# Kernel optimization log

Measured on AMD Instinct MI355X. Metric: run time of the kernel, lower is better.

The kernel has to match this reference:

```python
import math
import jax, jax.numpy as jnp
from jax import lax

D_MODEL = 1024
BATCH = 8
SEQ = 2048
DEPTH = 1
DEC_BATCH = 32
DEC_SEQ = 32
PAST_LEN = 4096

CHUNK = 64
Q_BLOCK = 128
D_INNER = 2 * D_MODEL
SSM_HEAD_DIM = 64
SSM_HEADS = D_INNER // SSM_HEAD_DIM
SSM_GROUPS = 8
HEADS_PER_GROUP = SSM_HEADS // SSM_GROUPS
SSM_STATE = 128
CONV_WIDTH = 4
CONV_DIM = D_INNER + 2 * SSM_GROUPS * SSM_STATE
MLA_HEADS = 16
QK_NOPE = 128
QK_ROPE = 64
V_HEAD = 128
Q_RANK = 512
KV_RANK = 512
ROPE_THETA = 10000.0
ATTN_SCALE = (QK_NOPE + QK_ROPE) ** -0.5
D_FF = 4 * D_MODEL
RMS_EPS = 1e-6
LN_EPS = 1e-5
ALPHA = (2 * DEPTH) ** 0.25
BETA = (8 * DEPTH) ** -0.25
IN_SPLITS = [2 * D_MODEL,
             2 * D_MODEL + D_INNER,
             2 * D_MODEL + D_INNER + CONV_DIM,
             2 * D_MODEL + D_INNER + CONV_DIM + SSM_HEADS,
             2 * D_MODEL + D_INNER + CONV_DIM + SSM_HEADS + Q_RANK]
IN_COLS = 2 * D_MODEL + D_INNER + CONV_DIM + SSM_HEADS + Q_RANK + KV_RANK + QK_ROPE


def _rmsnorm(t):
    tf = t.astype(jnp.float32)
    return (tf * lax.rsqrt(jnp.mean(tf * tf, axis=-1, keepdims=True) + RMS_EPS)).astype(t.dtype)


def _layernorm(t, g, b):
    tf = t.astype(jnp.float32)
    mu = jnp.mean(tf, axis=-1, keepdims=True)
    var = jnp.mean(jnp.square(tf - mu), axis=-1, keepdims=True)
    return ((tf - mu) * lax.rsqrt(var + LN_EPS)).astype(t.dtype) * g + b


def _rope(t, pos):
    inv = ROPE_THETA ** (-jnp.arange(0, QK_ROPE, 2, dtype=jnp.float32) / QK_ROPE)
    ang = pos.astype(jnp.float32)[:, None] * inv[None, :]
    cos = jnp.cos(ang)[None, :, None, :].astype(t.dtype)
    sin = jnp.sin(ang)[None, :, None, :].astype(t.dtype)
    t1, t2 = jnp.split(t, 2, axis=-1)
    return jnp.concatenate([t1 * cos - t2 * sin, t1 * sin + t2 * cos], axis=-1)


def _causal_conv(xbc, conv_state, conv_w, conv_b):
    L = xbc.shape[1]
    xp = jnp.concatenate([conv_state, xbc], axis=1)
    out = conv_b + sum(xp[:, k:k + L] * conv_w[k] for k in range(CONV_WIDTH))
    return jax.nn.silu(out), xp[:, L:]


def _ssd(xh, dt, a, bm, cm, s0, chunk):
    bsz, L = xh.shape[:2]
    nc = L // chunk

    def blocks(t):
        return jnp.moveaxis(t.reshape(bsz, nc, chunk, *t.shape[2:]), 1, 0)

    causal = jnp.tril(jnp.ones((chunk, chunk), dtype=bool))[None, :, :, None, None]

    def step(s, inp):
        xc, dtc, bc, cc = inp
        dtype = xc.dtype
        acum = jnp.cumsum((dtc * a).astype(jnp.float32), axis=1)
        seg = jnp.where(causal, acum[:, :, None] - acum[:, None, :], -jnp.inf)
        xdt = xc * dtc[..., None]
        cb = jnp.einsum('bign,bjgn->bijg', cc, bc)
        y = jnp.einsum('bijg,bijgr,bjgrp->bigrp', cb, jnp.exp(seg).astype(dtype), xdt)
        y = y + jnp.einsum('bign,bgrpn->bigrp', cc, s) * jnp.exp(acum).astype(dtype)[..., None]
        w_end = jnp.exp(acum[:, -1:] - acum).astype(dtype)
        s_new = (s * jnp.exp(acum[:, -1]).astype(dtype)[..., None, None]
                 + jnp.einsum('bjgr,bjgn,bjgrp->bgrpn', w_end, bc, xdt))
        return s_new.astype(s.dtype), y

    s_fin, ys = lax.scan(step, s0, (blocks(xh), blocks(dt), blocks(bm), blocks(cm)))
    return jnp.moveaxis(ys, 0, 1).reshape(xh.shape), s_fin


def _mla_attend(q_nope, q_pe, ckv, kpe, w_uk, w_uv, q_pos, k_pos):
    q_lat = jnp.einsum('bqhd,chd->bqhc', q_nope, w_uk)
    s = (jnp.einsum('bqhc,bkc->bhqk', q_lat, ckv)
         + jnp.einsum('bqhr,bkr->bhqk', q_pe, kpe)).astype(jnp.float32) * ATTN_SCALE
    mask = (k_pos[None, :] // CHUNK) <= (q_pos[:, None] // CHUNK)
    p = jax.nn.softmax(jnp.where(mask[None, None], s, -jnp.inf), axis=-1).astype(ckv.dtype)
    o_lat = jnp.einsum('bhqk,bkc->bqhc', p, ckv)
    return jnp.einsum('bqhc,chv->bqhv', o_lat, w_uv)


def _layer(x, pos0, lp, past):
    bsz, L, _ = x.shape
    dtype = x.dtype
    proj = x @ lp['w_in']
    gate_pre, z, xbc, dt_raw, q_a, kv_a = jnp.split(proj, IN_SPLITS, axis=-1)
    g_ssm, g_mla = jnp.split(jax.nn.sigmoid(gate_pre + lp['b_gate']), 2, axis=-1)
    pos = pos0 + jnp.arange(L, dtype=jnp.int32)

    if past is None:
        conv_state = jnp.zeros((bsz, CONV_WIDTH - 1, CONV_DIM), dtype)
        s0 = jnp.zeros((bsz, SSM_GROUPS, HEADS_PER_GROUP, SSM_HEAD_DIM, SSM_STATE), dtype)
        chunk = CHUNK
    else:
        conv_state = past['conv']
        s0 = past['ssm'].reshape(bsz, SSM_GROUPS, HEADS_PER_GROUP, SSM_HEAD_DIM, SSM_STATE)
        chunk = L
    xbc, conv_new = _causal_conv(xbc, conv_state, lp['conv_w'], lp['conv_b'])
    xs, bm, cm = jnp.split(xbc, [D_INNER, D_INNER + SSM_GROUPS * SSM_STATE], axis=-1)
    xh = xs.reshape(bsz, L, SSM_GROUPS, HEADS_PER_GROUP, SSM_HEAD_DIM)
    bm = bm.reshape(bsz, L, SSM_GROUPS, SSM_STATE)
    cm = cm.reshape(bsz, L, SSM_GROUPS, SSM_STATE)
    dt = jax.nn.softplus(dt_raw + lp['dt_bias']).reshape(bsz, L, SSM_GROUPS, HEADS_PER_GROUP)
    a = -jnp.exp(lp['a_log']).reshape(SSM_GROUPS, HEADS_PER_GROUP)
    yh, s_fin = _ssd(xh, dt, a, bm, cm, s0, chunk)
    yh = yh + xh * lp['d_skip'].reshape(SSM_GROUPS, HEADS_PER_GROUP, 1)
    yg = (yh.reshape(bsz, L, D_INNER) * jax.nn.silu(z)).reshape(bsz, L, SSM_GROUPS, D_INNER // SSM_GROUPS)
    yg = _rmsnorm(yg).reshape(bsz, L, D_INNER) * lp['ssm_norm_g']
    y_ssm = yg @ lp['w_ssm_proj']

    q = ((_rmsnorm(q_a) * lp['q_norm_g']) @ lp['w_q_b']).reshape(bsz, L, MLA_HEADS, QK_NOPE + QK_ROPE)
    q_nope, q_pe = jnp.split(q, [QK_NOPE], axis=-1)
    q_pe = _rope(q_pe, pos)
    ckv, kpe = jnp.split(kv_a, [KV_RANK], axis=-1)
    ckv = _rmsnorm(ckv) * lp['kv_norm_g']
    kpe = _rope(kpe[:, :, None, :], pos)[:, :, 0, :]
    if past is None:
        def block(i):
            q0 = i * Q_BLOCK
            return _mla_attend(lax.dynamic_slice_in_dim(q_nope, q0, Q_BLOCK, axis=1),
                               lax.dynamic_slice_in_dim(q_pe, q0, Q_BLOCK, axis=1),
                               ckv, kpe, lp['w_uk'], lp['w_uv'],
                               q0 + jnp.arange(Q_BLOCK, dtype=jnp.int32), pos)
        o = lax.map(block, jnp.arange(L // Q_BLOCK, dtype=jnp.int32))
        o = jnp.moveaxis(o, 0, 1).reshape(bsz, L, MLA_HEADS * V_HEAD)
    else:
        ckv_all = jnp.concatenate([past['ckv'], ckv], axis=1)
        kpe_all = jnp.concatenate([past['kpe'], kpe], axis=1)
        k_pos = jnp.arange(ckv_all.shape[1], dtype=jnp.int32)
        o = _mla_attend(q_nope, q_pe, ckv_all, kpe_all, lp['w_uk'], lp['w_uv'], pos, k_pos)
        o = o.reshape(bsz, L, MLA_HEADS * V_HEAD)
    y_mla = o @ lp['w_mla_proj']

    mix = (g_ssm * y_ssm + g_mla * y_mla) @ lp['w_out']
    h = _layernorm(ALPHA * x + mix, lp['ln1_g'], lp['ln1_b'])
    ff = jnp.square(jax.nn.relu(h @ lp['w_up'])) @ lp['w_down']
    y = _layernorm(ALPHA * h + ff, lp['ln2_g'], lp['ln2_b'])
    s_fin = s_fin.reshape(bsz, SSM_HEADS, SSM_HEAD_DIM, SSM_STATE)
    return y, ckv, kpe, s_fin, conv_new


def setup_inputs(seed: int = 0) -> dict:
    key = jax.random.key(seed)
    ks = jax.random.split(key, 32)
    f32 = jnp.float32
    nrm = lambda k, shape, s: jax.random.normal(k, shape, f32) * s
    dt0 = jnp.exp(jax.random.uniform(ks[8], (DEPTH, SSM_HEADS), f32) * (math.log(0.1) - math.log(0.001)) + math.log(0.001))
    return {
        'x_prompt': nrm(ks[0], (BATCH, SEQ, D_MODEL), 1.0),
        'x_sample': nrm(ks[1], (DEC_BATCH, DEC_SEQ, D_MODEL), 1.0),
        'cache_ckv': nrm(ks[2], (DEPTH, DEC_BATCH, PAST_LEN, KV_RANK), 1.0),
        'cache_kpe': nrm(ks[3], (DEPTH, DEC_BATCH, PAST_LEN, QK_ROPE), 1.0),
        'state_ssm': nrm(ks[4], (DEPTH, DEC_BATCH, SSM_HEADS, SSM_HEAD_DIM, SSM_STATE), 0.5),
        'state_conv': nrm(ks[5], (DEPTH, DEC_BATCH, CONV_WIDTH - 1, CONV_DIM), 1.0),
        'w_in': nrm(ks[6], (DEPTH, D_MODEL, IN_COLS), D_MODEL ** -0.5),
        'b_gate': nrm(ks[7], (DEPTH, 2 * D_MODEL), 0.02),
        'conv_w': nrm(ks[9], (DEPTH, CONV_WIDTH, CONV_DIM), CONV_WIDTH ** -0.5),
        'conv_b': nrm(ks[10], (DEPTH, CONV_DIM), 0.02),
        'dt_bias': dt0 + jnp.log(-jnp.expm1(-dt0)),
        'a_log': jnp.log(jax.random.uniform(ks[11], (DEPTH, SSM_HEADS), f32, 1.0, 16.0)),
        'd_skip': 1.0 + nrm(ks[12], (DEPTH, SSM_HEADS), 0.02),
        'ssm_norm_g': 1.0 + nrm(ks[13], (DEPTH, D_INNER), 0.02),
        'w_ssm_proj': nrm(ks[14], (DEPTH, D_INNER, D_MODEL), BETA * D_INNER ** -0.5),
        'q_norm_g': 1.0 + nrm(ks[15], (DEPTH, Q_RANK), 0.02),
        'w_q_b': nrm(ks[16], (DEPTH, Q_RANK, MLA_HEADS * (QK_NOPE + QK_ROPE)), Q_RANK ** -0.5),
        'kv_norm_g': 1.0 + nrm(ks[17], (DEPTH, KV_RANK), 0.02),
        'w_uk': nrm(ks[18], (DEPTH, KV_RANK, MLA_HEADS, QK_NOPE), KV_RANK ** -0.5),
        'w_uv': nrm(ks[19], (DEPTH, KV_RANK, MLA_HEADS, V_HEAD), BETA * KV_RANK ** -0.5),
        'w_mla_proj': nrm(ks[20], (DEPTH, MLA_HEADS * V_HEAD, D_MODEL), BETA * (MLA_HEADS * V_HEAD) ** -0.5),
        'w_out': nrm(ks[21], (DEPTH, D_MODEL, D_MODEL), BETA * D_MODEL ** -0.5),
        'ln1_g': 1.0 + nrm(ks[22], (DEPTH, D_MODEL), 0.02),
        'ln1_b': nrm(ks[23], (DEPTH, D_MODEL), 0.02),
        'w_up': nrm(ks[24], (DEPTH, D_MODEL, D_FF), BETA * D_MODEL ** -0.5),
        'w_down': nrm(ks[25], (DEPTH, D_FF, D_MODEL), BETA * D_FF ** -0.5),
        'ln2_g': 1.0 + nrm(ks[26], (DEPTH, D_MODEL), 0.02),
        'ln2_b': nrm(ks[27], (DEPTH, D_MODEL), 0.02),
    }


def reference(x_prompt, x_sample, cache_ckv, cache_kpe, state_ssm, state_conv,
              w_in, b_gate, conv_w, conv_b, dt_bias, a_log, d_skip, ssm_norm_g, w_ssm_proj,
              q_norm_g, w_q_b, kv_norm_g, w_uk, w_uv, w_mla_proj, w_out,
              ln1_g, ln1_b, w_up, w_down, ln2_g, ln2_b):
    yp, ys = x_prompt, x_sample
    st_p, st_s = [], []
    for i in range(DEPTH):
        lp = dict(w_in=w_in[i], b_gate=b_gate[i], conv_w=conv_w[i], conv_b=conv_b[i],
                  dt_bias=dt_bias[i], a_log=a_log[i], d_skip=d_skip[i], ssm_norm_g=ssm_norm_g[i],
                  w_ssm_proj=w_ssm_proj[i], q_norm_g=q_norm_g[i], w_q_b=w_q_b[i],
                  kv_norm_g=kv_norm_g[i], w_uk=w_uk[i], w_uv=w_uv[i], w_mla_proj=w_mla_proj[i],
# ... rest of the reference not shown
```

## Files before the change

kernel.hip:

```cpp
#include <hip/hip_runtime.h>
#include <cstdio>
#include <cstdint>

#ifndef MK_PER_PHASE
#define MK_PER_PHASE 0
#endif

#ifndef DIAG_REP
#define DIAG_REP 0
#endif
#ifndef DIAG_DUP_G1
#define DIAG_DUP_G1 1
#define DIAG_DUP_G2 1
#define DIAG_DUP_SSD 1
#define DIAG_DUP_ATT 0
#define DIAG_SMODE 0
#define DIAG_PMODE 0
#endif
#define NREP(k) (((DIAG_REP >> (k)) & 1) ? 2 : 1)
#define LAS __attribute__((address_space(3)))
#define GAS __attribute__((address_space(1)))
typedef unsigned short bf16_t;
typedef short bf16x8 __attribute__((ext_vector_type(8)));
typedef float f32x4 __attribute__((ext_vector_type(4)));
// ... 5 lines not shown
constexpr int MP = BATCH * SEQ, MS = DEC_BATCH * DEC_SEQ, M = MP + MS;
constexpr int D_INNER = 2048, NHEADS = 32, HDIM = 64, NGROUPS = 8, NSTATE = 128, CONV_DIM = 4096;
constexpr int MLA_H = 16, QK_NOPE = 128, QK_ROPE = 64, V_HEAD = 128, Q_RANK = 512, KV_RANK = 512, QHD = 192;
constexpr int D_FF = 4096, IN_COLS = 9312, NPROJ = 9472;
constexpr float RMS_EPS = 1e-6f, LN_EPS = 1e-5f;
constexpr float ALPHA = 1.189207115002721f;
constexpr int SMALL_LD = 1280;

constexpr size_t O_YP = 0, O_YS = 16777216, O_CKVP = 17825792, O_KPEP = 26214400, O_SSMP = 27262976, O_CONVP = 29360128,
                 O_CKVS = 29458432, O_KPES = 29982720, O_SSMS = 30048256, O_CONVS = 38436864;

constexpr size_t MiB = 1u << 20;
constexpr size_t WS_CTL = 0, CTL_ZERO_BYTES = 1 * MiB;
constexpr size_t WS_ROPE = 1 * MiB;
constexpr size_t WS_WIN = 2 * MiB, WS_WQ = 21 * MiB, WS_WUK = 24 * MiB, WS_WUV = 26 * MiB, WS_BQL = 28 * MiB, WS_WUKB = 32 * MiB,
                 WS_WQL = 35 * MiB, WS_WSSM = 43 * MiB, WS_WMLA = 47 * MiB, WS_WOUT = 51 * MiB, WS_WUP = 53 * MiB, WS_WDOWN = 61 * MiB;
constexpr size_t WS_XBC = 72 * MiB;
constexpr size_t WS_Z = 208 * MiB;
constexpr size_t WS_G = 276 * MiB;
constexpr size_t WS_SMALL = 344 * MiB;
constexpr size_t WS_KN = 344 * MiB, WS_V = 408 * MiB;
constexpr size_t WS_XB = 472 * MiB;
constexpr size_t WS_QAN = 472 * MiB, WS_CKVN = 489 * MiB;
constexpr size_t WS_Q = 506 * MiB;
constexpr size_t WS_U = 506 * MiB, WS_HB = 540 * MiB;
constexpr size_t WS_QLAT = 608 * MiB;
constexpr size_t WS_YZ = 624 * MiB;
constexpr size_t WS_O = 692 * MiB;
constexpr size_t WS_KPER = 760 * MiB, WS_DT = 763 * MiB, WS_SSQ = 766 * MiB;
constexpr size_t WS_CACHE = 769 * MiB;
constexpr int KVLEN = PAST + DEC_SEQ;
constexpr size_t WS_XACT = 692 * MiB;
constexpr size_t WS_BCACT = 916 * MiB;
constexpr size_t WS_END = 984 * MiB;
constexpr size_t WS_A1 = WS_XBC, WS_T1 = WS_Z, WS_V2 = WS_Z, WS_HF = WS_G;

constexpr int CW_BAR = 4096;
constexpr int CW_QUEUE = 16384;

constexpr int LDS_BYTES = 147456;
constexpr int LDSCTL_OFF = LDS_BYTES - 512, MISC_OFF = LDSCTL_OFF + 320;
constexpr int NWAVES = 8, NTHREADS = 512;

#define LDS_WAIT() asm volatile("s_waitcnt lgkmcnt(0)" ::: "memory")
#define VM_WAIT() asm volatile("s_waitcnt vmcnt(0)" ::: "memory")
__device__ __forceinline__ unsigned f2bf(float f) { unsigned u = __builtin_bit_cast(unsigned, f); return (u + 0x7fffu + ((u >> 16) & 1u)) >> 16; }
__device__ __forceinline__ unsigned pk2(float lo, float hi) { return f2bf(lo) | (f2bf(hi) << 16); }
__device__ __forceinline__ float bf2f(unsigned short b) { return __builtin_bit_cast(float, (unsigned)b << 16); }
__device__ __forceinline__ float bflo(unsigned w) { return __builtin_bit_cast(float, w << 16); }
__device__ __forceinline__ float bfhi(unsigned w) { return __builtin_bit_cast(float, w & 0xffff0000u); }
__device__ __forceinline__ float wave_sum(float v) {
#pragma unroll
    for (int o = 1; o < 64; o <<= 1) v += __shfl_xor(v, o);
    return v;
}
__device__ __forceinline__ float sigmoidf_(float x) { return __builtin_amdgcn_rcpf(1.f + __builtin_amdgcn_exp2f(-1.4426950408889634f * x)); }
__device__ __forceinline__ float siluf_(float x) { return x * __builtin_amdgcn_rcpf(1.f + __builtin_amdgcn_exp2f(-1.4426950408889634f * x)); }

namespace pg8 {
constexpr int BM = 256, BK = 64, HALF = 128, HTB = HALF * BK * 2, STAGE_BYTES = 8 * HTB;
__host__ __device__ __forceinline__ int lds_byte(int r, int c) { const int st = (r >> 4) * 2 + (c >> 5), rr = r & 15, cc = c & 31, ob = rr * 64 + cc * 2; return st * 1024 + (ob ^ (((ob >> 9) & 1) << 5)); }
__host__ __device__ __forceinline__ void stage_rc(int b, int& R, int& C) { const int st = b / 1024, sb = b % 1024, swz = sb ^ (((sb >> 9) & 1) << 5); R = (st >> 1) * 16 + swz / 64; C = (st & 1) * 32 + (swz % 64) / 2; }
__host__ __device__ __forceinline__ int perm32(int rho) { const int n = rho >> 4, i = rho & 15; return 8 * (i >> 2) + 4 * n + (i & 3); }

struct Unit { const char* a; const char* b; int pm, pn, seg; };

__device__ __forceinline__ unsigned cvt_pk_bf16(float lo, float hi) { unsigned r; asm volatile("v_cvt_pk_bf16_f32 %0, %1, %2" : "=v"(r) : "v"(lo), "v"(hi)); return r; }
// ... 229 lines not shown
    for (int i = gt; i < 20480; i += NGT) ((u32x4*)(ws + WS_WIN + (size_t)9312 * 1024 * 2))[i] = (u32x4){0u, 0u, 0u, 0u};
    {
        const f32x4* xp = (const f32x4*)args.in[0]; const f32x4* xs = (const f32x4*)args.in[1]; u32x4* xb = (u32x4*)(ws + WS_XB);
        const int n8p = MP * D_MODEL / 8, n8 = M * D_MODEL / 8;
        for (int i0 = gt; i0 < n8; i0 += 4 * NGT) {
            f32x4 a[4], b[4];
#pragma unroll
            for (int u = 0; u < 4; ++u) { const int i = i0 + u * NGT; const int ii = (i < n8) ? i : 0; const f32x4* src = (ii < n8p) ? xp + 2 * (size_t)ii : xs + 2 * (size_t)(ii - n8p); a[u] = src[0]; b[u] = src[1]; }
#pragma unroll
            for (int u = 0; u < 4; ++u) { const int i = i0 + u * NGT; if (i < n8) xb[i] = (u32x4){pk2(a[u].x, a[u].y), pk2(a[u].z, a[u].w), pk2(b[u].x, b[u].y), pk2(b[u].z, b[u].w)}; }
        }
    }
    {
        const f32x4* src = (const f32x4*)args.in[18]; u32x4* dst = (u32x4*)(ws + WS_WUKB);
        for (int i = gt; i < 512 * 2048 / 8; i += NGT) { const f32x4 a = src[2 * (size_t)i], b = src[2 * (size_t)i + 1]; dst[i] = (u32x4){pk2(a.x, a.y), pk2(a.z, a.w), pk2(b.x, b.y), pk2(b.z, b.w)}; }
        for (int i = gt; i < 64; i += NGT) dst[512 * 2048 / 8 + i] = (u32x4){0u, 0u, 0u, 0u};
    }
    {
        const float* wq = args.in[16]; u32x4* dst = (u32x4*)(ws + WS_BQL);
        for (int i = gt; i < 16 * 512 * 32; i += NGT) {
            const int d8 = i & 31, r = (i >> 5) & 511, h = i >> 14;
            u32x4 o = (u32x4){0u, 0u, 0u, 0u};
            if (d8 < 16) { const f32x4* s = (const f32x4*)(wq + (size_t)r * 3072 + h * 192 + d8 * 8); const f32x4 a = s[0], b = s[1]; o = (u32x4){pk2(a.x, a.y), pk2(a.z, a.w), pk2(b.x, b.y), pk2(b.z, b.w)}; }
            dst[i] = o;
        }
    }
    {
        float* ct = (float*)(ws + WS_ROPE); float* st = ct + 2080 * 32;
        for (int i = gt; i < 2080 * 32; i += NGT) {
            const int p = i >> 5, j = i & 31; const float pos = (float)(p < 2048 ? p : 4096 + (p - 2048));
            const float inv = powf(10000.0f, -(float)(2 * j) / 64.0f); const float ang = pos * inv;
            ct[i] = cosf(ang); st[i] = sinf(ang);
        }
    }
}

struct EpiStore {
    static constexpr bool PERM = true;
    bf16_t *b0, *b1, *b2, *b3; int l0, l1, l2, l3;
    __device__ __forceinline__ void operator()(const f32x4 (&acc)[2][2][4][2], const pg8::Unit& u, int wr, int wc, int fr, int fq) const {
        bf16_t* b = (u.seg == 0) ? b0 : (u.seg == 1) ? b1 : (u.seg == 2) ? b2 : b3;
        const int ld = (u.seg == 0) ? l0 : (u.seg == 1) ? l1 : (u.seg == 2) ? l2 : l3;
        bf16_t* p = b + (size_t)(u.pm * 256 + wr * 64 + fr) * ld + u.pn * 256 + wc * 32 + 8 * fq;
#pragma unroll
        for (int ai = 0; ai < 2; ++ai)
#pragma unroll
            for (int m = 0; m < 4; ++m) { bf16_t* rowp = p + (size_t)(ai * 128 + m * 16) * ld;
#pragma unroll
                for (int bj = 0; bj < 2; ++bj) { const f32x4 v0 = acc[ai][bj][m][0], v1 = acc[ai][bj][m][1];
                    *(u32x4*)(rowp + bj * 128) = (u32x4){pg8::cvt_pk_bf16(v0[0], v0[1]), pg8::cvt_pk_bf16(v0[2], v0[3]), pg8::cvt_pk_bf16(v1[0], v1[1]), pg8::cvt_pk_bf16(v1[2], v1[3])}; } }
    }
};

struct EpiProj {
    static constexpr bool PERM = true;
    unsigned char* ws; float* out;
    __device__ __forceinline__ void operator()(const f32x4 (&acc)[2][2][4][2], const pg8::Unit& u, int wr, int wc, int fr, int fq) const {
        const int row0 = u.pm * 256 + wr * 64 + fr, colt = wc * 32 + 8 * fq;
        if (u.pn < 32) {
            bf16_t* base; int ldc, c0;
            if (u.pn < 8) { base = (bf16_t*)(ws + WS_G); ldc = 2048; c0 = u.pn * 256; }
            else if (u.pn < 16) { base = (bf16_t*)(ws + WS_Z); ldc = 2048; c0 = (u.pn - 8) * 256; }
            else { base = (bf16_t*)(ws + WS_XBC); ldc = 4096; c0 = (u.pn - 16) * 256; }
#pragma unroll
            for (int ai = 0; ai < 2; ++ai)
#pragma unroll
// ... 535 lines not shown


struct MixOrder {
    const char *A0, *B0, *A1, *B1; int G, c;
    __device__ __forceinline__ bool next(int i, pg8::Unit& u) const {
        const int idx = (i >> 1) * G + c; if (idx >= (MP / 256) * 4) return false;
        u.pm = idx >> 2; u.pn = idx & 3; u.seg = i & 1;
        u.a = ((i & 1) ? A1 : A0) + (size_t)u.pm * 256 * 2048 * 2; u.b = ((i & 1) ? B1 : B0) + (size_t)u.pn * 256 * 2048 * 2; return true;
    }
};
struct EpiMix {
    static constexpr bool PERM = true;
    const bf16_t* gates; const float* bgate; float* t1; bf16_t* uo;
    __device__ __forceinline__ void operator()(const f32x4 (&acc)[2][2][4][2], const pg8::Unit& u, int wr, int wc, int fr, int fq) const {
        const int row0 = u.pm * 256 + wr * 64 + fr, col0 = u.pn * 256 + wc * 32 + 8 * fq, gofs = u.seg ? 1024 : 0;
#pragma unroll
        for (int bj = 0; bj < 2; ++bj) { const int col = col0 + bj * 128;
            const f32x4 bg0 = *(const f32x4*)(bgate + gofs + col), bg1 = *(const f32x4*)(bgate + gofs + col + 4);
#pragma unroll
            for (int ai = 0; ai < 2; ++ai)
#pragma unroll
                for (int m = 0; m < 4; ++m) { const size_t row = (size_t)(row0 + ai * 128 + m * 16);
                    const u32x4 gv = *(const u32x4*)(gates + row * 2048 + gofs + col);
                    const f32x4 a0 = acc[ai][bj][m][0], a1 = acc[ai][bj][m][1];
                    f32x4 r0, r1;
                    r0[0] = sigmoidf_(bflo(gv[0]) + bg0[0]) * a0[0]; r0[1] = sigmoidf_(bfhi(gv[0]) + bg0[1]) * a0[1]; r0[2] = sigmoidf_(bflo(gv[1]) + bg0[2]) * a0[2]; r0[3] = sigmoidf_(bfhi(gv[1]) + bg0[3]) * a0[3];
                    r1[0] = sigmoidf_(bflo(gv[2]) + bg1[0]) * a1[0]; r1[1] = sigmoidf_(bfhi(gv[2]) + bg1[1]) * a1[1]; r1[2] = sigmoidf_(bflo(gv[3]) + bg1[2]) * a1[2]; r1[3] = sigmoidf_(bfhi(gv[3]) + bg1[3]) * a1[3];
                    float* tp = t1 + row * 1024 + col;
                    if (u.seg == 0) { *(f32x4*)tp = r0; *(f32x4*)(tp + 4) = r1; }
                    else { const f32x4 p0 = *(const f32x4*)tp, p1 = *(const f32x4*)(tp + 4); r0 = r0 + p0; r1 = r1 + p1;
                        *(u32x4*)(uo + row * 1024 + col) = (u32x4){pg8::cvt_pk_bf16(r0[0], r0[1]), pg8::cvt_pk_bf16(r0[2], r0[3]), pg8::cvt_pk_bf16(r1[0], r1[1]), pg8::cvt_pk_bf16(r1[2], r1[3])}; } } }
    }
};
template <int MODE> struct EpiRes {
    static constexpr bool PERM = true;
    const float* res0; const float* res1; float* out;
    __device__ __forceinline__ void operator()(const f32x4 (&acc)[2][2][4][2], const pg8::Unit& u, int wr, int wc, int fr, int fq) const {
        const int row0 = u.pm * 256 + wr * 64 + fr, col0 = u.pn * 256 + wc * 32 + 8 * fq;
#pragma unroll
        for (int ai = 0; ai < 2; ++ai)
#pragma unroll
            for (int m = 0; m < 4; ++m) { const int row = row0 + ai * 128 + m * 16;
                const float* rp = (MODE == 0 && row >= MP) ? res1 + (size_t)(row - MP) * 1024 : res0 + (size_t)row * 1024;
#pragma unroll
                for (int bj = 0; bj < 2; ++bj) { const int col = col0 + bj * 128;
                    const f32x4 x0 = *(const f32x4*)(rp + col), x1 = *(const f32x4*)(rp + col + 4);
                    *(f32x4*)(out + (size_t)row * 1024 + col) = x0 * ALPHA + acc[ai][bj][m][0]; *(f32x4*)(out + (size_t)row * 1024 + col + 4) = x1 * ALPHA + acc[ai][bj][m][1]; } }
    }
};
struct EpiRelu2 {
    static constexpr bool PERM = true;
    bf16_t* out;
    __device__ __forceinline__ void operator()(const f32x4 (&acc)[2][2][4][2], const pg8::Unit& u, int wr, int wc, int fr, int fq) const {
        bf16_t* p = out + (size_t)(u.pm * 256 + wr * 64 + fr) * 4096 + u.pn * 256 + wc * 32 + 8 * fq;
#pragma unroll
        for (int ai = 0; ai < 2; ++ai)
#pragma unroll
            for (int m = 0; m < 4; ++m)
#pragma unroll
                for (int bj = 0; bj < 2; ++bj) { f32x4 v0 = acc[ai][bj][m][0], v1 = acc[ai][bj][m][1];
#pragma unroll
                    for (int e = 0; e < 4; ++e) { const float a = fmaxf(v0[e], 0.f), b = fmaxf(v1[e], 0.f); v0[e] = a * a; v1[e] = b * b; }
                    *(u32x4*)(p + (size_t)(ai * 128 + m * 16) * 4096 + bj * 128) = (u32x4){pg8::cvt_pk_bf16(v0[0], v0[1]), pg8::cvt_pk_bf16(v0[2], v0[3]), pg8::cvt_pk_bf16(v1[0], v1[1]), pg8::cvt_pk_bf16(v1[2], v1[3])}; }
    }
};
template <bool FINAL> __device__ __forceinline__ void ln_rows(Frame& F, const float* src, const float* gam, const float* bet, float* dstf, bf16_t* dstb) {
    const int gw = F.vcu * NWAVES + F.wave, NGW = F.G * NWAVES, lane = F.lane;
    f32x4 gg[4], bb[4];
#pragma unroll
    for (int j = 0; j < 4; ++j) { gg[j] = *(const f32x4*)(gam + 4 * lane + 256 * j); bb[j] = *(const f32x4*)(bet + 4 * lane + 256 * j); }
    for (int m = gw; m < M; m += NGW) {
        const float* r = src + (size_t)m * 1024; f32x4 v[4]; float s = 0.f;
#pragma unroll
        for (int j = 0; j < 4; ++j) { v[j] = *(const f32x4*)(r + 4 * lane + 256 * j); s += (v[j].x + v[j].y) + (v[j].z + v[j].w); }
        const float mean = wave_sum(s) * (1.f / 1024.f); float s2 = 0.f;
#pragma unroll
        for (int j = 0; j < 4; ++j) { v[j] = v[j] - mean; s2 += (v[j].x * v[j].x + v[j].y * v[j].y) + (v[j].z * v[j].z + v[j].w * v[j].w); }
        const float rstd = 1.f / sqrtf(wave_sum(s2) * (1.f / 1024.f) + LN_EPS);
        float* of = FINAL ? ((m < MP) ? F.out + O_YP + (size_t)m * 1024 : F.out + O_YS + (size_t)(m - MP) * 1024) : dstf + (size_t)m * 1024;
#pragma unroll
        for (int j = 0; j < 4; ++j) { const f32x4 o = v[j] * rstd * gg[j] + bb[j]; *(f32x4*)(of + 4 * lane + 256 * j) = o;
            if (!FINAL) *(u32x2*)(dstb + (size_t)m * 1024 + 4 * lane + 256 * j) = (u32x2){pk2(o.x, o.y), pk2(o.z, o.w)}; }
    }
}
__device__ __forceinline__ void yz_norm_item(Frame& F, const float* gain, int pm) {
    const int lane = F.lane; unsigned char* ws = F.ws;
    f32x4 g0[4], g1[4];
#pragma unroll
    for (int i = 0; i < 4; ++i) { const int ch = lane * 8 + 512 * i; g0[i] = *(const f32x4*)(gain + ch); g1[i] = *(const f32x4*)(gain + ch + 4); }
#pragma unroll 1
    for (int hb = 0; hb < 4; ++hb) {
        u32x4 v[2][4]; f32x4 q4[2][4];
#pragma unroll
        for (int r = 0; r < 2; ++r) { const size_t row = (size_t)pm * 64 + F.wave * 8 + hb * 2 + r; const bf16_t* p = (const bf16_t*)(ws + WS_YZ) + row * 2048; const float* sq = (const float*)(ws + WS_SSQ) + row * 32;
#pragma unroll
            for (int i = 0; i < 4; ++i) { const int ch = lane * 8 + 512 * i; v[r][i] = *(const u32x4*)(p + ch); q4[r][i] = *(const f32x4*)(sq + 4 * (ch >> 8)); } }
// ... 58 lines not shown
    unsigned* ctl = (unsigned*)(args.ws + WS_CTL);
    volatile LAS unsigned* MISC = (volatile LAS unsigned*)(F.lds + MISC_OFF);
    for (int u = F.tid; u < (LDS_BYTES - LDSCTL_OFF) / 4; u += NTHREADS) ((LAS unsigned*)(F.lds + LDSCTL_OFF))[u] = 0u;
    __syncthreads();
    XcdBarrier bar; bar.bar = ctl + CW_BAR; bar.x = 0; bar.st = nullptr;
#if !MK_PER_PHASE
    bar = xcd_barrier_post(ctl + CW_BAR, MISC + 8);
#define GRID_BAR() xcd_barrier(bar)
#else
#define GRID_BAR() do {} while (0)
#endif
    const int lo = args.ph_lo, hi = args.ph_hi;
#define IN(k) (lo <= (k) && (k) < hi)
#define BOTH(k) (IN(k) && IN((k) + 1))

    if (IN(0)) { for (int rep = 0; rep < NREP(0); ++rep) { p0_prologue(F, args); if (BOTH(0)) GRID_BAR(); } }
    if (IN(1)) {
        unsigned char* ws = args.ws;
        {
            pg8::SegOrder S; S.nseg = 1; S.G = F.G; S.c = (int)blockIdx.x; S.dup = 1;
            S.s[0] = pg8::Seg{(const char*)(ws + WS_XB), (const char*)(ws + WS_WIN), M / 256, NPROJ / 256, 0, (M / 256) * (NPROJ / 256), (size_t)256 * 1024 * 2, (size_t)256 * 1024 * 2};
            S.total = S.s[0].count; S.dup = DIAG_DUP_G1;
            EpiProj E{ws, args.out};
            pg8::gemm_phase<EpiProj, pg8::SegOrder>(F.lds, 1024, 1024, 1024, S, E);
        }
        {
            pg8::WqlOrder S{(const char*)(ws + WS_WUKB), (const char*)(ws + WS_BQL), F.G, (int)blockIdx.x};
            bf16_t* wq = (bf16_t*)(ws + WS_WQL); EpiStore E{wq, wq, wq, wq, 512, 512, 512, 512};
            pg8::gemm_phase<EpiStore, pg8::WqlOrder>(F.lds, 256, 2048, 256, S, E);
        }
        if (BOTH(1)) GRID_BAR();
    }
    if (IN(2)) { p1b_rows(F, args);
        for (int item = F.vcu; item < (M / 64) * 8; item += F.G) conv_item(F, args, item);
        if (BOTH(2)) GRID_BAR(); }
    if (IN(3)) {
        unsigned char* ws = args.ws;
        for (int item = F.vcu; item < 1280 + (DIAG_DUP_SSD == 2 ? 1280 : DIAG_DUP_SSD == 3 ? 256 : DIAG_DUP_SSD == 4 ? 1024 : 0); item += F.G) ssd_item(F, args, item < 1280 ? item : (DIAG_DUP_SSD == 4 ? item - 1024 : item - 1280));
        {
            pg8::SegOrder S; S.nseg = 4; S.G = F.G; S.c = (int)blockIdx.x; S.dup = DIAG_DUP_G2;
            const size_t pt = (size_t)256 * 512 * 2;
            S.s[0] = pg8::Seg{(const char*)(ws + WS_QAN), (const char*)(ws + WS_WQ), M / 256, 12, 0, (M / 256) * 12, pt, pt};
            S.s[1] = pg8::Seg{(const char*)(ws + WS_CKVN), (const char*)(ws + WS_WUK), MP / 256, 8, 816, 512, pt, pt};
            S.s[2] = pg8::Seg{(const char*)(ws + WS_CKVN), (const char*)(ws + WS_WUV), MP / 256, 8, 1328, 512, pt, pt};
            S.s[3] = pg8::Seg{(const char*)(ws + WS_QAN) + (size_t)MP * 512 * 2, (const char*)(ws + WS_WQL), MS / 256, 32, 1840, 128, pt, pt};
            S.total = 1968;
            EpiStore E{(bf16_t*)(ws + WS_Q), (bf16_t*)(ws + WS_KN), (bf16_t*)(ws + WS_V), (bf16_t*)(ws + WS_QLAT), 3072, 2048, 2048, 8192};
            pg8::gemm_phase<EpiStore, pg8::SegOrder>(F.lds, 512, 512, 512, S, E);
        }
        if (BOTH(3)) GRID_BAR();
    }
    if (IN(4)) for (int rep = 0; rep < NREP(4); ++rep) {
        constexpr int NNORM = M / 64;
        const int NITEMS = 128 + NNORM + 1024;
        bool pinned = (F.vcu & 1) == 0 && (F.vcu >> 1) < 128;
        for (;;) {
            __syncthreads();
            if (F.tid == 0) MISC[0] = pinned ? (unsigned)(F.vcu >> 1) : 128u + __hip_atomic_fetch_add(ctl + CW_QUEUE + 64 * rep, 1u, __ATOMIC_RELAXED, __HIP_MEMORY_SCOPE_AGENT);
            __syncthreads();
            pinned = false;
            const int item = (int)MISC[0];
            if (item >= NITEMS) break;
            if (item < 128) attn_sample_item<0>(F, item >> 2, item & 3);
            else if (item < 128 + NNORM) yz_norm_item(F, args.in[13], item - 128);
            else { const int j = item - 128 - NNORM, qb = 7 - (j >> 7), bh = j & 127; attn_prompt_unit<0>(F, bh >> 4, bh & 15, qb); }
        }
        if (BOTH(4)) GRID_BAR();
    }
    if (IN(5)) for (int rep = 0; rep < NREP(5); ++rep) {
        unsigned char* ws = args.ws;
        MixOrder S{(const char*)(ws + WS_YZ), (const char*)(ws + WS_WSSM), (const char*)(ws + WS_O), (const char*)(ws + WS_WMLA), F.G, (int)blockIdx.x};
        EpiMix E{(const bf16_t*)(ws + WS_G), args.in[7], (float*)(ws + WS_T1), (bf16_t*)(ws + WS_U)};
        pg8::gemm_phase<EpiMix, MixOrder>(F.lds, 2048, 2048, 2048, S, E);
        for (int tile = F.vcu; tile < 256; tile += F.G) {
            const int rt = tile >> 4, ctile = tile & 15, row = MP + rt * 64 + (F.tid >> 3), col = ctile * 64 + (F.tid & 7) * 8;
            const bf16_t* gp = (const bf16_t*)(ws + WS_G) + (size_t)row * 2048 + col; const float* bg = args.in[7] + col;
            float v[8], r1[8];
            sgemm_tile(F, (const bf16_t*)(ws + WS_YZ) + (size_t)(MP + rt * 64) * 2048, 2048, (const bf16_t*)(ws + WS_WSSM) + (size_t)(ctile * 64) * 2048, 2048, 2048, v);
            { const u32x4 gv = *(const u32x4*)gp;
#pragma unroll
              for (int e = 0; e < 8; ++e) { const float gg = (e & 1) ? bfhi(gv[e >> 1]) : bflo(gv[e >> 1]); r1[e] = sigmoidf_(gg + bg[e]) * v[e]; } }
            sgemm_tile(F, (const bf16_t*)(ws + WS_O) + (size_t)(MP + rt * 64) * 2048, 2048, (const bf16_t*)(ws + WS_WMLA) + (size_t)(ctile * 64) * 2048, 2048, 2048, v);
            { const u32x4 gv = *(const u32x4*)(gp + 1024);
#pragma unroll
              for (int e = 0; e < 8; ++e) { const float gg = (e & 1) ? bfhi(gv[e >> 1]) : bflo(gv[e >> 1]); r1[e] += sigmoidf_(gg + bg[1024 + e]) * v[e]; } }
            *(u32x4*)((bf16_t*)(ws + WS_U) + (size_t)row * 1024 + col) = (u32x4){pk2(r1[0], r1[1]), pk2(r1[2], r1[3]), pk2(r1[4], r1[5]), pk2(r1[6], r1[7])};
        }
        if (BOTH(5)) GRID_BAR();
    }
    if (IN(6)) for (int rep = 0; rep < NREP(6); ++rep) {
        unsigned char* ws = args.ws;
        pg8::SegOrder S; S.nseg = 1; S.G = F.G; S.c = (int)blockIdx.x; S.dup = 1;
        S.s[0] = pg8::Seg{(const char*)(ws + WS_U), (const char*)(ws + WS_WOUT), MP / 256, 4, 0, (MP / 256) * 4, (size_t)256 * 1024 * 2, (size_t)256 * 1024 * 2}; S.total = S.s[0].count;
        EpiRes<0> E{args.in[0], args.in[1], (float*)(ws + WS_HF)};
        pg8::gemm_phase<EpiRes<0>, pg8::SegOrder>(F.lds, 1024, 1024, 1024, S, E);
        for (int tile = F.vcu; tile < 256; tile += F.G) {
            const int rt = tile >> 4, ctile = tile & 15, row = MP + rt * 64 + (F.tid >> 3), col = ctile * 64 + (F.tid & 7) * 8;
            float v[8];
            sgemm_tile(F, (const bf16_t*)(ws + WS_U) + (size_t)(MP + rt * 64) * 1024, 1024, (const bf16_t*)(ws + WS_WOUT) + (size_t)(ctile * 64) * 1024, 1024, 1024, v);
            const float* xr = args.in[1] + (size_t)(row - MP) * 1024 + col; const f32x4 x0 = *(const f32x4*)xr, x1 = *(const f32x4*)(xr + 4);
            float* op = (float*)(ws + WS_HF) + (size_t)row * 1024 + col;
            *(f32x4*)op = (f32x4){x0[0] * ALPHA + v[0], x0[1] * ALPHA + v[1], x0[2] * ALPHA + v[2], x0[3] * ALPHA + v[3]};
            *(f32x4*)(op + 4) = (f32x4){x1[0] * ALPHA + v[4], x1[1] * ALPHA + v[5], x1[2] * ALPHA + v[6], x1[3] * ALPHA + v[7]};
        }
        if (BOTH(6)) GRID_BAR();
    }
    if (IN(7)) { ln_rows<false>(F, (const float*)(args.ws + WS_HF), args.in[22], args.in[23], (float*)(args.ws + WS_HF), (bf16_t*)(args.ws + WS_HB)); if (BOTH(7)) GRID_BAR(); }
    if (IN(8)) for (int rep = 0; rep < NREP(8); ++rep) {
        unsigned char* ws = args.ws;
        pg8::SegOrder S; S.nseg = 1; S.G = F.G; S.c = (int)blockIdx.x; S.dup = 1;
        S.s[0] = pg8::Seg{(const char*)(ws + WS_HB), (const char*)(ws + WS_WUP), M / 256, 16, 0, (M / 256) * 16, (size_t)256 * 1024 * 2, (size_t)256 * 1024 * 2}; S.total = S.s[0].count;
        EpiRelu2 E{(bf16_t*)(ws + WS_A1)};
        pg8::gemm_phase<EpiRelu2, pg8::SegOrder>(F.lds, 1024, 1024, 1024, S, E);
        if (BOTH(8)) GRID_BAR();
    }
    if (IN(9)) for (int rep = 0; rep < NREP(9); ++rep) {
        unsigned char* ws = args.ws;
        pg8::SegOrder S; S.nseg = 1; S.G = F.G; S.c = (int)blockIdx.x; S.dup = 1;
        S.s[0] = pg8::Seg{(const char*)(ws + WS_A1), (const char*)(ws + WS_WDOWN), MP / 256, 4, 0, (MP / 256) * 4, (size_t)256 * 4096 * 2, (size_t)256 * 4096 * 2}; S.total = S.s[0].count;
        EpiRes<1> E{(const float*)(ws + WS_HF), nullptr, (float*)(ws + WS_V2)};
        pg8::gemm_phase<EpiRes<1>, pg8::SegOrder>(F.lds, 4096, 4096, 4096, S, E);
        for (int tile = F.vcu; tile < 256; tile += F.G) {
            const int rt = tile >> 4, ctile = tile & 15, row = MP + rt * 64 + (F.tid >> 3), col = ctile * 64 + (F.tid & 7) * 8;
            float v[8];
            sgemm_tile(F, (const bf16_t*)(ws + WS_A1) + (size_t)(MP + rt * 64) * 4096, 4096, (const bf16_t*)(ws + WS_WDOWN) + (size_t)(ctile * 64) * 4096, 4096, 4096, v);
            const float* xr = (const float*)(ws + WS_HF) + (size_t)row * 1024 + col; const f32x4 x0 = *(const f32x4*)xr, x1 = *(const f32x4*)(xr + 4);
            float* op = (float*)(ws + WS_V2) + (size_t)row * 1024 + col;
            *(f32x4*)op = (f32x4){x0[0] * ALPHA + v[0], x0[1] * ALPHA + v[1], x0[2] * ALPHA + v[2], x0[3] * ALPHA + v[3]};
            *(f32x4*)(op + 4) = (f32x4){x1[0] * ALPHA + v[4], x1[1] * ALPHA + v[5], x1[2] * ALPHA + v[6], x1[3] * ALPHA + v[7]};
        }
        if (BOTH(9)) GRID_BAR();
    }
    if (IN(10)) { ln_rows<true>(F, (const float*)(args.ws + WS_V2), args.in[26], args.in[27], nullptr, nullptr); }
#undef IN
#undef BOTH
}

extern "C" void kernel_launch(void* const* d_in, const int* in_sizes, int n_in, void* d_out, int out_size, void* d_ws, size_t ws_size, hipStream_t stream) {
    static int grid = 0;
    if (grid == 0) {
        int dev = 0, cus = 0;
        if (hipGetDevice(&dev) != hipSuccess || hipDeviceGetAttribute(&cus, hipDeviceAttributeMultiprocessorCount, dev) != hipSuccess) { fprintf(stderr, "kernel_launch: device query failed\n"); grid = -1; return; }
        if (hipFuncSetAttribute((const void*)fwd_kernel, hipFuncAttributeMaxDynamicSharedMemorySize, LDS_BYTES) != hipSuccess) { fprintf(stderr, "kernel_launch: hipFuncSetAttribute failed\n"); grid = -1; return; }
        int per_cu = 0;
        (void)hipOccupancyMaxActiveBlocksPerMultiprocessor(&per_cu, (const void*)fwd_kernel, NTHREADS, LDS_BYTES);
        (void)hipGetLastError();
        if (ws_size < WS_END) { fprintf(stderr, "kernel_launch: workspace too small (%zu < %zu)\n", ws_size, (size_t)WS_END); grid = -1; return; }
        grid = cus;
    }
    if (grid < 0) return;
    (void)hipMemsetAsync((char*)d_ws + WS_CTL, 0, CTL_ZERO_BYTES, stream);
    Args a{};
    for (int i = 0; i < 28; ++i) a.in[i] = (const float*)d_in[i];
    a.out = (float*)d_out; a.ws = (unsigned char*)d_ws;
#if MK_PER_PHASE
    for (int p = 0; p < N_PHASES; ++p) { a.ph_lo = p; a.ph_hi = p + 1; hipLaunchKernelGGL(fwd_kernel, dim3(grid), dim3(NTHREADS), LDS_BYTES, stream, a); }
#else
    a.ph_lo = 0; a.ph_hi = N_PHASES; hipLaunchKernelGGL(fwd_kernel, dim3(grid), dim3(NTHREADS), LDS_BYTES, stream, a);
#endif
}
```

Measured before the change: 1.890 ms.

## Fold LN1 into out-projection and up-projection epilogues, removing the LN1 pass

Removes the standalone LN1 row pass and its grid barrier. The out-projection epilogue now writes the residual sum, a gamma-scaled bf16 copy for the up GEMM, and per-row sum and sum-of-squares accumulated by atomics. The up-projection epilogue applies the normalisation algebraically using precomputed column sums of gamma·W_up and beta·W_up. The down-projection epilogue recomputes h from the stored stats. In exchange it adds atomics, a one-pass variance formula that loses some precision, and normalisation happening after the bf16 matmul.

```diff
diff --git a/kernel.hip b/kernel.hip
--- a/kernel.hip
+++ b/kernel.hip
@@ -61,7 +61,10 @@
 constexpr int KVLEN = PAST + DEC_SEQ;
 constexpr size_t WS_XACT = 692 * MiB;
 constexpr size_t WS_BCACT = 916 * MiB;
-constexpr size_t WS_END = 984 * MiB;
+constexpr size_t WS_GWP = 984 * MiB;
+constexpr size_t WS_GW = 985 * MiB;
+constexpr size_t WS_ST = 986 * MiB;
+constexpr size_t WS_END = 987 * MiB;
 constexpr size_t WS_A1 = WS_XBC, WS_T1 = WS_Z, WS_V2 = WS_Z, WS_HF = WS_G;
 
 constexpr int CW_BAR = 4096;
@@ -357,6 +360,13 @@
             const float inv = powf(10000.0f, -(float)(2 * j) / 64.0f); const float ang = pos * inv;
             ct[i] = cosf(ang); st[i] = sinf(ang);
         }
+    }
+    {
+        const float* wup = args.in[24]; const float* g1 = args.in[22]; const float* b1 = args.in[23]; float* part = (float*)(ws + WS_GWP);
+        for (int i = gt; i < 32 * 4096; i += NGT) { const int n = i & 4095, ks = i >> 12; float sg = 0.f, sb = 0.f;
+#pragma unroll 8
+            for (int k = 0; k < 32; ++k) { const float wv_ = wup[(size_t)(ks * 32 + k) * 4096 + n]; sg += g1[ks * 32 + k] * wv_; sb += b1[ks * 32 + k] * wv_; }
+            part[(ks * 2) * 4096 + n] = sg; part[(ks * 2 + 1) * 4096 + n] = sb; }
     }
 }
 
@@ -958,36 +968,69 @@
                         *(u32x4*)(uo + row * 1024 + col) = (u32x4){pg8::cvt_pk_bf16(r0[0], r0[1]), pg8::cvt_pk_bf16(r0[2], r0[3]), pg8::cvt_pk_bf16(r1[0], r1[1]), pg8::cvt_pk_bf16(r1[2], r1[3])}; } } }
     }
 };
-template <int MODE> struct EpiRes {
+struct EpiV1 {
     static constexpr bool PERM = true;
-    const float* res0; const float* res1; float* out;
+    const float* xin; const float* g1; float* v1o; bf16_t* ao; float* st;
     __device__ __forceinline__ void operator()(const f32x4 (&acc)[2][2][4][2], const pg8::Unit& u, int wr, int wc, int fr, int fq) const {
         const int row0 = u.pm * 256 + wr * 64 + fr, col0 = u.pn * 256 + wc * 32 + 8 * fq;
+        f32x4 gA[2][2];
+#pragma unroll
+        for (int bj = 0; bj < 2; ++bj) { gA[bj][0] = *(const f32x4*)(g1 + col0 + bj * 128); gA[bj][1] = *(const f32x4*)(g1 + col0 + bj * 128 + 4); }
 #pragma unroll
         for (int ai = 0; ai < 2; ++ai)
 #pragma unroll
-            for (int m = 0; m < 4; ++m) { const int row = row0 + ai * 128 + m * 16;
-                const float* rp = (MODE == 0 && row >= MP) ? res1 + (size_t)(row - MP) * 1024 : res0 + (size_t)row * 1024;
+            for (int m = 0; m < 4; ++m) { const int row = row0 + ai * 128 + m * 16; const float* rp = xin + (size_t)row * 1024; float s1 = 0.f, s2 = 0.f;
 #pragma unroll
                 for (int bj = 0; bj < 2; ++bj) { const int col = col0 + bj * 128;
                     const f32x4 x0 = *(const f32x4*)(rp + col), x1 = *(const f32x4*)(rp + col + 4);
-                    *(f32x4*)(out + (size_t)row * 1024 + col) = x0 * ALPHA + acc[ai][bj][m][0]; *(f32x4*)(out + (size_t)row * 1024 + col + 4) = x1 * ALPHA + acc[ai][bj][m][1]; } }
+                    const f32x4 a = x0 * ALPHA + acc[ai][bj][m][0], b = x1 * ALPHA + acc[ai][bj][m][1];
+                    *(f32x4*)(v1o + (size_t)row * 1024 + col) = a; *(f32x4*)(v1o + (size_t)row * 1024 + col + 4) = b;
+                    s1 += ((a[0] + a[1]) + (a[2] + a[3])) + ((b[0] + b[1]) + (b[2] + b[3]));
+                    s2 += ((a[0] * a[0] + a[1] * a[1]) + (a[2] * a[2] + a[3] * a[3])) + ((b[0] * b[0] + b[1] * b[1]) + (b[2] * b[2] + b[3] * b[3]));
+                    const f32x4 ga = a * gA[bj][0], gb = b * gA[bj][1];
+                    *(u32x4*)(ao + (size_t)row * 1024 + col) = (u32x4){pg8::cvt_pk_bf16(ga[0], ga[1]), pg8::cvt_pk_bf16(ga[2], ga[3]), pg8::cvt_pk_bf16(gb[0], gb[1]), pg8::cvt_pk_bf16(gb[2], gb[3])}; }
+                s1 += __shfl_xor(s1, 16); s1 += __shfl_xor(s1, 32); s2 += __shfl_xor(s2, 16); s2 += __shfl_xor(s2, 32);
+                if (fq == 0) { atomicAdd(st + 2 * (size_t)row, s1); atomicAdd(st + 2 * (size_t)row + 1, s2); } }
+    }
+};
+struct EpiV2 {
+    static constexpr bool PERM = true;
+    const float* v1i; const float* st; const float* g1; const float* b1; float* out;
+    __device__ __forceinline__ void operator()(const f32x4 (&acc)[2][2][4][2], const pg8::Unit& u, int wr, int wc, int fr, int fq) const {
+        const int row0 = u.pm * 256 + wr * 64 + fr, col0 = u.pn * 256 + wc * 32 + 8 * fq;
+        f32x4 gA[2][2], bA[2][2];
+#pragma unroll
+        for (int bj = 0; bj < 2; ++bj) { gA[bj][0] = *(const f32x4*)(g1 + col0 + bj * 128) * ALPHA; gA[bj][1] = *(const f32x4*)(g1 + col0 + bj * 128 + 4) * ALPHA; bA[bj][0] = *(const f32x4*)(b1 + col0 + bj * 128) * ALPHA; bA[bj][1] = *(const f32x4*)(b1 + col0 + bj * 128 + 4) * ALPHA; }
+#pragma unroll
+        for (int ai = 0; ai < 2; ++ai)
+#pragma unroll
+            for (int m = 0; m < 4; ++m) { const int row = row0 + ai * 128 + m * 16; const float* rp = v1i + (size_t)row * 1024;
+                const f32x2 ss = *(const f32x2*)(st + 2 * (size_t)row); const float mu = ss.x * (1.f / 1024.f), rs = 1.0f / sqrtf(ss.y * (1.f / 1024.f) - mu * mu + LN_EPS);
+#pragma unroll
+                for (int bj = 0; bj < 2; ++bj) { const int col = col0 + bj * 128;
+                    const f32x4 x0 = (*(const f32x4*)(rp + col) - mu) * rs, x1 = (*(const f32x4*)(rp + col + 4) - mu) * rs;
+                    *(f32x4*)(out + (size_t)row * 1024 + col) = x0 * gA[bj][0] + bA[bj][0] + acc[ai][bj][m][0]; *(f32x4*)(out + (size_t)row * 1024 + col + 4) = x1 * gA[bj][1] + bA[bj][1] + acc[ai][bj][m][1]; } }
     }
 };
 struct EpiRelu2 {
     static constexpr bool PERM = true;
-    bf16_t* out;
+    bf16_t* out; const float* st; const float* gw;
     __device__ __forceinline__ void operator()(const f32x4 (&acc)[2][2][4][2], const pg8::Unit& u, int wr, int wc, int fr, int fq) const {
-        bf16_t* p = out + (size_t)(u.pm * 256 + wr * 64 + fr) * 4096 + u.pn * 256 + wc * 32 + 8 * fq;
+        const int row0 = u.pm * 256 + wr * 64 + fr, col0 = u.pn * 256 + wc * 32 + 8 * fq;
+        bf16_t* p = out + (size_t)row0 * 4096 + col0;
+        f32x4 gA[2][2], bA[2][2];
+#pragma unroll
+        for (int bj = 0; bj < 2; ++bj) { gA[bj][0] = *(const f32x4*)(gw + col0 + bj * 128); gA[bj][1] = *(const f32x4*)(gw + col0 + bj * 128 + 4); bA[bj][0] = *(const f32x4*)(gw + 4096 + col0 + bj * 128); bA[bj][1] = *(const f32x4*)(gw + 4096 + col0 + bj * 128 + 4); }
 #pragma unroll
         for (int ai = 0; ai < 2; ++ai)
 #pragma unroll
-            for (int m = 0; m < 4; ++m)
-#pragma unroll
-                for (int bj = 0; bj < 2; ++bj) { f32x4 v0 = acc[ai][bj][m][0], v1 = acc[ai][bj][m][1];
+            for (int m = 0; m < 4; ++m) { const int row = row0 + ai * 128 + m * 16;
+                const f32x2 ss = *(const f32x2*)(st + 2 * (size_t)row); const float mu = ss.x * (1.f / 1024.f), rs = 1.0f / sqrtf(ss.y * (1.f / 1024.f) - mu * mu + LN_EPS), rm = rs * mu;
+#pragma unroll
+                for (int bj = 0; bj < 2; ++bj) { f32x4 v0 = acc[ai][bj][m][0] * rs - gA[bj][0] * rm + bA[bj][0], v1 = acc[ai][bj][m][1] * rs - gA[bj][1] * rm + bA[bj][1];
 #pragma unroll
                     for (int e = 0; e < 4; ++e) { const float a = fmaxf(v0[e], 0.f), b = fmaxf(v1[e], 0.f); v0[e] = a * a; v1[e] = b * b; }
-                    *(u32x4*)(p + (size_t)(ai * 128 + m * 16) * 4096 + bj * 128) = (u32x4){pg8::cvt_pk_bf16(v0[0], v0[1]), pg8::cvt_pk_bf16(v0[2], v0[3]), pg8::cvt_pk_bf16(v1[0], v1[1]), pg8::cvt_pk_bf16(v1[2], v1[3])}; }
+                    *(u32x4*)(p + (size_t)(ai * 128 + m * 16) * 4096 + bj * 128) = (u32x4){pg8::cvt_pk_bf16(v0[0], v0[1]), pg8::cvt_pk_bf16(v0[2], v0[3]), pg8::cvt_pk_bf16(v1[0], v1[1]), pg8::cvt_pk_bf16(v1[2], v1[3])}; } }
     }
 };
 template <bool FINAL> __device__ __forceinline__ void ln_rows(Frame& F, const float* src, const float* gam, const float* bet, float* dstf, bf16_t* dstb) {
@@ -1112,6 +1155,14 @@
         if (BOTH(1)) GRID_BAR();
     }
     if (IN(2)) { p1b_rows(F, args);
+        {
+            const int gt = F.vcu * NTHREADS + F.tid, NGT = F.G * NTHREADS; const float* part = (const float*)(args.ws + WS_GWP); float* gwv = (float*)(args.ws + WS_GW); float* stz = (float*)(args.ws + WS_ST);
+            for (int i = gt; i < 2 * 4096; i += NGT) { const int n = i & 4095, wh = i >> 12; float a = 0.f;
+#pragma unroll 8
+                for (int ks = 0; ks < 32; ++ks) a += part[(ks * 2 + wh) * 4096 + n];
+                gwv[i] = a; }
+            for (int i = gt; i < M * 2; i += NGT) stz[i] = 0.f;
+        }
         for (int item = F.vcu; item < (M / 64) * 8; item += F.G) conv_item(F, args, item);
         if (BOTH(2)) GRID_BAR(); }
     if (IN(3)) {
@@ -1172,25 +1223,31 @@
         unsigned char* ws = args.ws;
         pg8::SegOrder S; S.nseg = 1; S.G = F.G; S.c = (int)blockIdx.x; S.dup = 1;
         S.s[0] = pg8::Seg{(const char*)(ws + WS_U), (const char*)(ws + WS_WOUT), MP / 256, 4, 0, (MP / 256) * 4, (size_t)256 * 1024 * 2, (size_t)256 * 1024 * 2}; S.total = S.s[0].count;
-        EpiRes<0> E{args.in[0], args.in[1], (float*)(ws + WS_HF)};
-        pg8::gemm_phase<EpiRes<0>, pg8::SegOrder>(F.lds, 1024, 1024, 1024, S, E);
+        EpiV1 E{args.in[0], args.in[22], (float*)(ws + WS_HF), (bf16_t*)(ws + WS_HB), (float*)(ws + WS_ST)};
+        pg8::gemm_phase<EpiV1, pg8::SegOrder>(F.lds, 1024, 1024, 1024, S, E);
         for (int tile = F.vcu; tile < 256; tile += F.G) {
             const int rt = tile >> 4, ctile = tile & 15, row = MP + rt * 64 + (F.tid >> 3), col = ctile * 64 + (F.tid & 7) * 8;
             float v[8];
             sgemm_tile(F, (const bf16_t*)(ws + WS_U) + (size_t)(MP + rt * 64) * 1024, 1024, (const bf16_t*)(ws + WS_WOUT) + (size_t)(ctile * 64) * 1024, 1024, 1024, v);
             const float* xr = args.in[1] + (size_t)(row - MP) * 1024 + col; const f32x4 x0 = *(const f32x4*)xr, x1 = *(const f32x4*)(xr + 4);
+            const f32x4 g0 = *(const f32x4*)(args.in[22] + col), g1v = *(const f32x4*)(args.in[22] + col + 4);
+            const f32x4 a = (f32x4){x0[0] * ALPHA + v[0], x0[1] * ALPHA + v[1], x0[2] * ALPHA + v[2], x0[3] * ALPHA + v[3]}, b = (f32x4){x1[0] * ALPHA + v[4], x1[1] * ALPHA + v[5], x1[2] * ALPHA + v[6], x1[3] * ALPHA + v[7]};
             float* op = (float*)(ws + WS_HF) + (size_t)row * 1024 + col;
-            *(f32x4*)op = (f32x4){x0[0] * ALPHA + v[0], x0[1] * ALPHA + v[1], x0[2] * ALPHA + v[2], x0[3] * ALPHA + v[3]};
-            *(f32x4*)(op + 4) = (f32x4){x1[0] * ALPHA + v[4], x1[1] * ALPHA + v[5], x1[2] * ALPHA + v[6], x1[3] * ALPHA + v[7]};
+            *(f32x4*)op = a; *(f32x4*)(op + 4) = b;
+            const f32x4 ga = a * g0, gb = b * g1v;
+            *(u32x4*)((bf16_t*)(ws + WS_HB) + (size_t)row * 1024 + col) = (u32x4){pk2(ga[0], ga[1]), pk2(ga[2], ga[3]), pk2(gb[0], gb[1]), pk2(gb[2], gb[3])};
+            float s1 = ((a[0] + a[1]) + (a[2] + a[3])) + ((b[0] + b[1]) + (b[2] + b[3]));
+            float s2 = ((a[0] * a[0] + a[1] * a[1]) + (a[2] * a[2] + a[3] * a[3])) + ((b[0] * b[0] + b[1] * b[1]) + (b[2] * b[2] + b[3] * b[3]));
+            s1 += __shfl_xor(s1, 1); s1 += __shfl_xor(s1, 2); s1 += __shfl_xor(s1, 4); s2 += __shfl_xor(s2, 1); s2 += __shfl_xor(s2, 2); s2 += __shfl_xor(s2, 4);
+            if ((F.tid & 7) == 0) { float* stp = (float*)(ws + WS_ST) + 2 * (size_t)row; atomicAdd(stp, s1); atomicAdd(stp + 1, s2); }
         }
         if (BOTH(6)) GRID_BAR();
     }
-    if (IN(7)) { ln_rows<false>(F, (const float*)(args.ws + WS_HF), args.in[22], args.in[23], (float*)(args.ws + WS_HF), (bf16_t*)(args.ws + WS_HB)); if (BOTH(7)) GRID_BAR(); }
     if (IN(8)) for (int rep = 0; rep < NREP(8); ++rep) {
         unsigned char* ws = args.ws;
         pg8::SegOrder S; S.nseg = 1; S.G = F.G; S.c = (int)blockIdx.x; S.dup = 1;
         S.s[0] = pg8::Seg{(const char*)(ws + WS_HB), (const char*)(ws + WS_WUP), M / 256, 16, 0, (M / 256) * 16, (size_t)256 * 1024 * 2, (size_t)256 * 1024 * 2}; S.total = S.s[0].count;
-        EpiRelu2 E{(bf16_t*)(ws + WS_A1)};
+        EpiRelu2 E{(bf16_t*)(ws + WS_A1), (const float*)(ws + WS_ST), (const float*)(ws + WS_GW)};
         pg8::gemm_phase<EpiRelu2, pg8::SegOrder>(F.lds, 1024, 1024, 1024, S, E);
         if (BOTH(8)) GRID_BAR();
     }
@@ -1198,16 +1255,19 @@
         unsigned char* ws = args.ws;
         pg8::SegOrder S; S.nseg = 1; S.G = F.G; S.c = (int)blockIdx.x; S.dup = 1;
         S.s[0] = pg8::Seg{(const char*)(ws + WS_A1), (const char*)(ws + WS_WDOWN), MP / 256, 4, 0, (MP / 256) * 4, (size_t)256 * 4096 * 2, (size_t)256 * 4096 * 2}; S.total = S.s[0].count;
-        EpiRes<1> E{(const float*)(ws + WS_HF), nullptr, (float*)(ws + WS_V2)};
-        pg8::gemm_phase<EpiRes<1>, pg8::SegOrder>(F.lds, 4096, 4096, 4096, S, E);
+        EpiV2 E{(const float*)(ws + WS_HF), (const float*)(ws + WS_ST), args.in[22], args.in[23], (float*)(ws + WS_V2)};
+        pg8::gemm_phase<EpiV2, pg8::SegOrder>(F.lds, 4096, 4096, 4096, S, E);
         for (int tile = F.vcu; tile < 256; tile += F.G) {
             const int rt = tile >> 4, ctile = tile & 15, row = MP + rt * 64 + (F.tid >> 3), col = ctile * 64 + (F.tid & 7) * 8;
             float v[8];
             sgemm_tile(F, (const bf16_t*)(ws + WS_A1) + (size_t)(MP + rt * 64) * 4096, 4096, (const bf16_t*)(ws + WS_WDOWN) + (size_t)(ctile * 64) * 4096, 4096, 4096, v);
             const float* xr = (const float*)(ws + WS_HF) + (size_t)row * 1024 + col; const f32x4 x0 = *(const f32x4*)xr, x1 = *(const f32x4*)(xr + 4);
+            const f32x2 ss = *(const f32x2*)((const float*)(ws + WS_ST) + 2 * (size_t)row); const float mu = ss.x * (1.f / 1024.f), rs = 1.0f / sqrtf(ss.y * (1.f / 1024.f) - mu * mu + LN_EPS);
+            const f32x4 g0 = *(const f32x4*)(args.in[22] + col), g1v = *(const f32x4*)(args.in[22] + col + 4), b0 = *(const f32x4*)(args.in[23] + col), b1v = *(const f32x4*)(args.in[23] + col + 4);
+            const f32x4 h0 = (x0 - mu) * rs * g0 + b0, h1 = (x1 - mu) * rs * g1v + b1v;
             float* op = (float*)(ws + WS_V2) + (size_t)row * 1024 + col;
-            *(f32x4*)op = (f32x4){x0[0] * ALPHA + v[0], x0[1] * ALPHA + v[1], x0[2] * ALPHA + v[2], x0[3] * ALPHA + v[3]};
-            *(f32x4*)(op + 4) = (f32x4){x1[0] * ALPHA + v[4], x1[1] * ALPHA + v[5], x1[2] * ALPHA + v[6], x1[3] * ALPHA + v[7]};
+            *(f32x4*)op = (f32x4){h0[0] * ALPHA + v[0], h0[1] * ALPHA + v[1], h0[2] * ALPHA + v[2], h0[3] * ALPHA + v[3]};
+            *(f32x4*)(op + 4) = (f32x4){h1[0] * ALPHA + v[4], h1[1] * ALPHA + v[5], h1[2] * ALPHA + v[6], h1[3] * ALPHA + v[7]};
         }
         if (BOTH(9)) GRID_BAR();
     }
```

Result: no change. 1.877 ms (-0.7%).
